# Kernel optimization log

Hardware: AMD Instinct MI355X
Metric: run time of the kernel (lower is better)

## Reference

```python
"""Hybrid streaming-encoder trunk: DEPTH layers, YOCO-style dual path.

Layers [0, DEPTH//2) use mixer A (chunk-causal gated linear attention, GLA);
layers [DEPTH//2, DEPTH) use mixer B (forgetting attention, FoX) reading ONE
shared K/V + forget-gate stream computed from the residual stream right after
the last A layer. Every layer is a macaron block:
  x += 1/2 SwiGLU(rmsnorm(x))
  x += W_out [main-mixer heads | 4 memory cross-attention heads](rmsnorm(x))
  x += 1/2 SwiGLU(rmsnorm(x))
Inputs : x (BATCH, SEQ, D_MODEL), mem (BATCH, 256, D_MODEL), weights.
Output : (BATCH, SEQ, D_MODEL).
"""
import jax, jax.numpy as jnp
from jax import lax
import numpy as np

D_MODEL = 2048
BATCH = 8
SEQ = 4096
DEPTH = 4

CHUNK = 64
Q_BLOCK = 128
HEAD_DIM = 128
MEM_TOKENS = 256
MEM_HEADS = 4
MEM_W = MEM_HEADS * HEAD_DIM
MIX_W = D_MODEL
MAIN_W = MIX_W - MEM_W
GLA_HEADS = 4
GLA_KEY = MAIN_W // 2
GLA_HK = GLA_KEY // GLA_HEADS
GLA_HV = MAIN_W // GLA_HEADS
GLA_GATE_RANK = 16
GLA_GATE_NORMALIZER = 16.0
FOX_HEADS = MAIN_W // HEAD_DIM
D_FF = 256 * ((8 * D_MODEL // 3 + 255) // 256)
A_IN = 2 * GLA_KEY + MAIN_W + GLA_GATE_RANK + MAIN_W + MEM_W
B_IN = 2 * MAIN_W + MEM_W
KV_SHARED = 2 * MAIN_W + FOX_HEADS
EPS = 1e-6


def _rmsnorm(x, g):
    xf = x.astype(jnp.float32)
    y = xf * lax.rsqrt(jnp.mean(xf * xf, axis=-1, keepdims=True) + EPS)
    return (y * g.astype(jnp.float32)).astype(x.dtype)


def _swiglu(h, w1, w3, w2):
    return (jax.nn.silu(h @ w1) * (h @ w3)) @ w2


def _gla_chunk_causal(q, k, v, log_a):
    """Chunk-causal GLA. q,k,log_a: (B,S,H,dk); v: (B,S,H,dv).
    State S_c = diag(prod_chunk a) S_{c-1} + sum_{s in c} (k_s * prod_{s<j<=end} a_j)^T v_s;
    every frame of chunk c reads o_t = q_t S_c (its whole chunk and all earlier ones)."""
    b, s, h, dk = q.shape
    dv = v.shape[-1]
    n = s // CHUNK

    def to_chunks(t):
        return jnp.moveaxis(t.reshape(b, n, CHUNK, h, t.shape[-1]), 1, 0)

    qc, kc, vc = to_chunks(q), to_chunks(k), to_chunks(v)
    cum = jnp.cumsum(to_chunks(log_a), axis=2)
    total = cum[:, :, -1:]
    k_dec = (kc.astype(jnp.float32) * jnp.exp(total - cum)).astype(k.dtype)
    a_chunk = jnp.exp(total[:, :, 0])

    def step(state, inp):
        q_c, k_c, v_c, a_c = inp
        state = a_c[..., None] * state + jnp.einsum(
            'bchk,bchv->bhkv', k_c, v_c, preferred_element_type=jnp.float32)
        out = jnp.einsum('bchk,bhkv->bchv', q_c.astype(jnp.float32), state)
        return state, out.astype(v_c.dtype)

    state0 = jnp.zeros((b, h, dk, dv), jnp.float32)
    _, o = lax.scan(step, state0, (qc, k_dec, vc, a_chunk))
    return jnp.moveaxis(o, 0, 1).reshape(b, s, h, dv)


def _forgetting_attention(q, k, v, cum_log_f):
    """FoX: softmax(q.k/sqrt(d) + c[t] - c[s]) over s <= t, c = cumsum log f.
    q,k,v: (B,S,H,D); cum_log_f: (B,H,S) float32. Swept in 128-query blocks,
    each block reads only the key prefix up to its last query."""
    b, s, h, d = q.shape
    scale = d ** -0.5
    outs = []
    for i in range(s // Q_BLOCK):
        q0 = i * Q_BLOCK
        q1 = q0 + Q_BLOCK
        logits = jnp.einsum('bqhd,bkhd->bhqk', q[:, q0:q1], k[:, :q1],
                            preferred_element_type=jnp.float32) * scale
        logits = logits + cum_log_f[:, :, q0:q1, None] - cum_log_f[:, :, None, :q1]
        causal = (q0 + jnp.arange(Q_BLOCK))[:, None] >= jnp.arange(q1)[None, :]
        p = jax.nn.softmax(jnp.where(causal, logits, -jnp.inf), axis=-1)
        outs.append(jnp.einsum('bhqk,bkhd->bqhd', p.astype(v.dtype), v[:, :q1]))
    return jnp.concatenate(outs, axis=1)


def _memory_attention(qm, mk, mv):
    """Cross-attention into memory tokens. qm: (B,S,Hm,D); mk,mv: (B,M,Hm,D)."""
    logits = jnp.einsum('bshd,bmhd->bhsm', qm, mk,
                        preferred_element_type=jnp.float32) * (qm.shape[-1] ** -0.5)
    p = jax.nn.softmax(logits, axis=-1)
    return jnp.einsum('bhsm,bmhd->bshd', p.astype(mv.dtype), mv)


def setup_inputs(seed: int = 0) -> dict:
    key = jax.random.key(seed)
    ks = jax.random.split(key, 32)
    f32 = jnp.float32
    n_a = DEPTH // 2
    n_b = DEPTH - n_a

    def w(k, shape, fan_in, scale=1.0):
        return jax.random.normal(k, shape, f32) * (scale * fan_in ** -0.5)

    def gain(k, shape):
        return 1.0 + 0.05 * jax.random.normal(k, shape, f32)

    return {
        "x": jax.random.normal(ks[0], (BATCH, SEQ, D_MODEL), f32),
        "mem": jax.random.normal(ks[1], (BATCH, MEM_TOKENS, D_MODEL), f32),
        "ffn_norm": gain(ks[2], (DEPTH, 2, D_MODEL)),
        "ffn_w1": w(ks[3], (DEPTH, 2, D_MODEL, D_FF), D_MODEL),
        "ffn_w3": w(ks[4], (DEPTH, 2, D_MODEL, D_FF), D_MODEL),
        "ffn_w2": w(ks[5], (DEPTH, 2, D_FF, D_MODEL), D_FF),
        "mix_norm": gain(ks[6], (DEPTH, D_MODEL)),
        "mem_norm": gain(ks[7], (DEPTH, D_MODEL)),
        "w_mem_kv": w(ks[8], (DEPTH, D_MODEL, 2 * MEM_W), D_MODEL),
        "mem_q_norm": gain(ks[9], (DEPTH, HEAD_DIM)),
        "mem_k_norm": gain(ks[10], (DEPTH, HEAD_DIM)),
        "w_out": w(ks[11], (DEPTH, MIX_W, D_MODEL), MIX_W),
        "a_w_in": w(ks[12], (n_a, D_MODEL, A_IN), D_MODEL),
        "a_w_gate_up": w(ks[13], (n_a, GLA_GATE_RANK, GLA_KEY), GLA_GATE_RANK),
        "a_b_gate": 0.1 * jax.random.normal(ks[14], (n_a, GLA_KEY), f32),
        "a_out_norm": gain(ks[15], (n_a, GLA_HV)),
        "b_w_in": w(ks[16], (n_b, D_MODEL, B_IN), D_MODEL),
        "b_q_norm": gain(ks[17], (n_b, HEAD_DIM)),
        "kv_norm": gain(ks[18], (D_MODEL,)),
        "w_kv": w(ks[19], (D_MODEL, KV_SHARED), D_MODEL),
        "b_f": jax.random.uniform(ks[20], (FOX_HEADS,), f32, 1.0, 5.0),
        "k_norm": gain(ks[21], (HEAD_DIM,)),
    }


def reference(x, mem, ffn_norm, ffn_w1, ffn_w3, ffn_w2, mix_norm, mem_norm,
              w_mem_kv, mem_q_norm, mem_k_norm, w_out, a_w_in, a_w_gate_up,
              a_b_gate, a_out_norm, b_w_in, b_q_norm, kv_norm, w_kv, b_f, k_norm):
    bsz, seq, _ = x.shape
    n_a = a_w_in.shape[0]
    a_split = list(np.cumsum([GLA_KEY, GLA_KEY, MAIN_W, GLA_GATE_RANK, MAIN_W]))
    b_split = [MAIN_W, 2 * MAIN_W]
    ks_shared = vs_shared = cum_shared = None

    for l in range(DEPTH):
        if l == n_a:
            hs = _rmsnorm(x, kv_norm)
            k_s, v_s, f_s = jnp.split(hs @ w_kv, b_split, axis=-1)
            ks_shared = _rmsnorm(k_s.reshape(bsz, seq, FOX_HEADS, HEAD_DIM), k_norm)
            vs_shared = v_s.reshape(bsz, seq, FOX_HEADS, HEAD_DIM)
            log_f = jax.nn.log_sigmoid((f_s + b_f).astype(jnp.float32))
            cum_shared = jnp.moveaxis(jnp.cumsum(log_f, axis=1), 1, 2)

        x = x + 0.5 * _swiglu(_rmsnorm(x, ffn_norm[l, 0]), ffn_w1[l, 0],
                              ffn_w3[l, 0], ffn_w2[l, 0])

        h = _rmsnorm(x, mix_norm[l])
        if l < n_a:
            q, k, v, lr, g, qm = jnp.split(h @ a_w_in[l], a_split, axis=-1)
            q = q.reshape(bsz, seq, GLA_HEADS, GLA_HK) * (GLA_HK ** -0.5)
            k = k.reshape(bsz, seq, GLA_HEADS, GLA_HK)
            v = v.reshape(bsz, seq, GLA_HEADS, GLA_HV)
            log_a = jax.nn.log_sigmoid(
                (lr @ a_w_gate_up[l] + a_b_gate[l]).astype(jnp.float32)) / GLA_GATE_NORMALIZER
            log_a = log_a.reshape(bsz, seq, GLA_HEADS, GLA_HK)
            o = _gla_chunk_causal(q, k, v, log_a)
            o = _rmsnorm(o, a_out_norm[l]) * jax.nn.silu(g.reshape(bsz, seq, GLA_HEADS, GLA_HV))
        else:
            j = l - n_a
            q, g, qm = jnp.split(h @ b_w_in[j], b_split, axis=-1)
            q = _rmsnorm(q.reshape(bsz, seq, FOX_HEADS, HEAD_DIM), b_q_norm[j])
            o = _forgetting_attention(q, ks_shared, vs_shared, cum_shared)
            o = o * jax.nn.sigmoid(g.reshape(bsz, seq, FOX_HEADS, HEAD_DIM))
        o = o.reshape(bsz, seq, MAIN_W)

        mh = _rmsnorm(mem, mem_norm[l])
        mkv = (mh @ w_mem_kv[l]).reshape(bsz, mem.shape[1], 2, MEM_HEADS, HEAD_DIM)
        mk = _rmsnorm(mkv[:, :, 0], mem_k_norm[l])
        mv = mkv[:, :, 1]
        qm = _rmsnorm(qm.reshape(bsz, seq, MEM_HEADS, HEAD_DIM), mem_q_norm[l])
        mo = _memory_attention(qm, mk, mv).reshape(bsz, seq, MEM_W)

        x = x + jnp.concatenate([o, mo], axis=-1) @ w_out[l]

        x = x + 0.5 * _swiglu(_rmsnorm(x, ffn_norm[l, 1]), ffn_w1[l, 1],
                              ffn_w3[l, 1], ffn_w2[l, 1])
    return x
```

## Files before the change

### kernel.hip

```cpp
#include <hip/hip_runtime.h>
#include <cstdio>
#include <cstdint>
__device__ __forceinline__ int lane_id_v() { int l; asm volatile("v_mbcnt_lo_u32_b32 %0, -1, 0\n\tv_mbcnt_hi_u32_b32 %0, -1, %0" : "=v"(l)); return l; }
namespace pg8 {
#define PG8_LAS __attribute__((address_space(3)))
typedef unsigned short bf16_t;
typedef short bf16x8 __attribute__((ext_vector_type(8)));
typedef float f32x4 __attribute__((ext_vector_type(4)));
typedef unsigned u32x4 __attribute__((ext_vector_type(4)));
constexpr int BM = 256, BK = 64, HALF = 128, HTB = HALF * BK * 2  , STAGE_BYTES = 8 * HTB, NXCD = 8, WGM = 8;

__host__ __device__ __forceinline__ int lds_byte(int r, int c) { const int st = (r >> 4) * 2 + (c >> 5), rr = r & 15, cc = c & 31, ob = rr * 64 + cc * 2; return st * 1024 + (ob ^ (((ob >> 9) & 1) << 5)); }
__host__ __device__ __forceinline__ void stage_rc(int b, int& R, int& C) { const int st = b / 1024, sb = b % 1024, swz = sb ^ (((sb >> 9) & 1) << 5); R = (st >> 1) * 16 + swz / 64; C = (st & 1) * 32 + (swz % 64) / 2; }
__host__ __device__ __forceinline__ int perm32(int rho) { const int n = rho >> 4, i = rho & 15; return 8 * (i >> 2) + 4 * n + (i & 3); }

struct Unit { int pm, pn; };
struct Gemm { const bf16_t* A; const bf16_t* Bt; int M, N, K; };

struct StaticOrder {
    int nM, nN, nwg, G, c;
    __host__ __device__ void init(int M, int N, int G_, int c_) { nM = M / BM; nN = N / BM; nwg = nM * nN; G = G_; c = c_; }
    __host__ __device__ bool next(int i, Unit& u) const {
        const long L = (long)i * G + c; if (L >= nwg) return false;
        int wgid = (int)L; { const int q = nwg / NXCD, r = nwg % NXCD, xcd = wgid % NXCD, off = wgid / NXCD; wgid = (xcd < r ? xcd * (q + 1) : r * (q + 1) + (xcd - r) * q) + off; }
// ... 60 lines not shown
#pragma unroll
            for (int m = 0; m < 4; ++m) ri[ai][m] = t[ai * 64 + m * 16 + fr];
    }
};
struct EpiSwiGLU {
    static constexpr bool PERM = true, AFTER_DRAIN = false;
    bf16_t* O; int ldc; RinvCache rc;
    __device__ __forceinline__ void operator()(const f32x4 (&acc)[2][2][4][2], const Unit& u, int wr, int wc, int fr, int fq) const {
        const int row0 = u.pm * BM + wr * 64 + fr, col0 = u.pn * HALF + wc * 32 + 8 * fq;
        float rit[2][4]; rc.get(rit, u, wr, wc, fr);
#pragma unroll
        for (int ai = 0; ai < 2; ++ai)
#pragma unroll
            for (int m = 0; m < 4; ++m) { bf16_t* rowp = O + (size_t)(row0 + ai * HALF + m * 16) * ldc + col0;
                const float ri = rit[ai][m];
                const f32x4 g0 = acc[ai][0][m][0] * ri, g1 = acc[ai][0][m][1] * ri, u0 = acc[ai][1][m][0] * ri, u1 = acc[ai][1][m][1] * ri;
                u32x4 w;
                w.x = pkbf(silu_f(g0[0]) * u0[0], silu_f(g0[1]) * u0[1]); w.y = pkbf(silu_f(g0[2]) * u0[2], silu_f(g0[3]) * u0[3]);
                w.z = pkbf(silu_f(g1[0]) * u1[0], silu_f(g1[1]) * u1[1]); w.w = pkbf(silu_f(g1[2]) * u1[2], silu_f(g1[3]) * u1[3]);
                *(u32x4*)rowp = w; }
    }
};
typedef unsigned u32x2 __attribute__((ext_vector_type(2)));
struct EpiResAdd {
    static constexpr bool PERM = true, AFTER_DRAIN = false;
    volatile PG8_LAS unsigned* PT; int slot_out, slot_ws; size_t xb_off, ss_off; int ldc; float scale;
    __device__ __forceinline__ void operator()(const f32x4 (&acc)[2][2][4][2], const Unit& u, int wr, int wc, int fr, int fq) const {
        typedef __attribute__((address_space(1))) unsigned char gchar;
        float* out = (float*)(gchar*)(((unsigned long long)__builtin_amdgcn_readfirstlane(PT[2 * slot_out + 1]) << 32) | (unsigned)__builtin_amdgcn_readfirstlane(PT[2 * slot_out]));
        unsigned char* ws = (unsigned char*)(gchar*)(((unsigned long long)__builtin_amdgcn_readfirstlane(PT[2 * slot_ws + 1]) << 32) | (unsigned)__builtin_amdgcn_readfirstlane(PT[2 * slot_ws]));
        const float* base = out; bf16_t* xb = (bf16_t*)(ws + xb_off); float* ss = (float*)(ws + ss_off);
        const int row0 = u.pm * BM + wr * 64 + fr, col0 = u.pn * BM + wc * 32 + 8 * fq;
#pragma unroll
        for (int ai = 0; ai < 2; ++ai) {
            f32x4 b[4][2][2];
#pragma unroll
            for (int m = 0; m < 4; ++m) { const size_t off = (size_t)(row0 + ai * HALF + m * 16) * ldc + col0;
#pragma unroll
                for (int bj = 0; bj < 2; ++bj)
#pragma unroll
                    for (int n = 0; n < 2; ++n) b[m][bj][n] = *(const f32x4*)(base + off + bj * HALF + n * 4); }
#pragma unroll
            for (int m = 0; m < 4; ++m) { const size_t off = (size_t)(row0 + ai * HALF + m * 16) * ldc + col0; float q = 0.f;
#pragma unroll
                for (int bj = 0; bj < 2; ++bj) { const f32x4 x0 = b[m][bj][0] + acc[ai][bj][m][0] * scale, x1 = b[m][bj][1] + acc[ai][bj][m][1] * scale;
                    *(f32x4*)(out + off + bj * HALF) = x0; *(f32x4*)(out + off + bj * HALF + 4) = x1;
                    q += ((x0[0] * x0[0] + x0[1] * x0[1]) + (x0[2] * x0[2] + x0[3] * x0[3])) + ((x1[0] * x1[0] + x1[1] * x1[1]) + (x1[2] * x1[2] + x1[3] * x1[3]));
                    u32x4 w; w.x = pkbf(x0[0], x0[1]); w.y = pkbf(x0[2], x0[3]); w.z = pkbf(x1[0], x1[1]); w.w = pkbf(x1[2], x1[3]); *(u32x4*)(xb + off + bj * HALF) = w; }
                {
                    q += __uint_as_float((unsigned)__builtin_amdgcn_ds_swizzle((int)__float_as_uint(q), (16 << 10) | 0x1f));
                    const auto rr = __builtin_amdgcn_permlane32_swap(__float_as_uint(q), __float_as_uint(q), false, false);
                    q = __uint_as_float(rr[0]) + __uint_as_float(rr[1]);
                    if (fq == 0) atomicAdd((unsigned long long*)ss + row0 + ai * HALF + m * 16, (unsigned long long)(q * 16777216.0f)); } }
            asm volatile("" ::: "memory"); }
    }
};
struct EpiF32 {
    static constexpr bool PERM = false, AFTER_DRAIN = false;
    float* C; int ldc;
    __device__ __forceinline__ void operator()(const f32x4 (&acc)[2][2][4][2], const Unit& u, int wr, int wc, int fr, int fq) const {
        const int row0 = u.pm * BM + wr * 64 + fr, col0 = u.pn * BM + wc * 32 + 4 * fq;
#pragma unroll
        for (int ai = 0; ai < 2; ++ai)
#pragma unroll
            for (int m = 0; m < 4; ++m) { float* rowp = C + (size_t)(row0 + ai * HALF + m * 16) * ldc + col0;
#pragma unroll
                for (int bj = 0; bj < 2; ++bj)
#pragma unroll
                    for (int n = 0; n < 2; ++n) *(f32x4*)(rowp + bj * HALF + n * 16) = acc[ai][bj][m][n]; }
    }
};
struct EpiB16 {
// ... 15 lines not shown
struct EpiKV {
    static constexpr bool PERM = true, AFTER_DRAIN = false;
    bf16_t* O; int ldc; float* F; RinvCache rc;
    __device__ __forceinline__ void operator()(const f32x4 (&acc)[2][2][4][2], const Unit& u, int wr, int wc, int fr, int fq) const {
        const int row0 = u.pm * BM + wr * 64 + fr;
        float rit[2][4]; rc.get(rit, u, wr, wc, fr);
        if (u.pn < 12) {
            const int col0 = u.pn * BM + wc * 32 + 8 * fq;
#pragma unroll
            for (int ai = 0; ai < 2; ++ai)
#pragma unroll
                for (int m = 0; m < 4; ++m) { bf16_t* rowp = O + (size_t)(row0 + ai * HALF + m * 16) * ldc + col0; const float ri = rit[ai][m];
#pragma unroll
                    for (int bj = 0; bj < 2; ++bj) { const f32x4 v0 = acc[ai][bj][m][0] * ri, v1 = acc[ai][bj][m][1] * ri;
                        u32x4 w; w.x = pkbf(v0[0], v0[1]); w.y = pkbf(v0[2], v0[3]); w.z = pkbf(v1[0], v1[1]); w.w = pkbf(v1[2], v1[3]);
                        *(u32x4*)(rowp + bj * HALF) = w; } }
        } else if (wc == 0 && fq < 2) {
#pragma unroll
            for (int ai = 0; ai < 2; ++ai)
#pragma unroll
                for (int m = 0; m < 4; ++m) { float* rowp = F + (size_t)(row0 + ai * HALF + m * 16) * 16 + 8 * fq; const float ri = rit[ai][m];
                    *(f32x4*)(rowp) = acc[ai][0][m][0] * ri; *(f32x4*)(rowp + 4) = acc[ai][0][m][1] * ri; }
        }
    }
};
template <class Epi, class Sched, bool ALIGN_EPI = false, bool SP2 = false>
__device__ __forceinline__ void gemm_phase(PG8_LAS unsigned char* lds, const Gemm g, const Sched& S, const Epi E, const int wave_in) {
    const int tid_l = wave_in * 64 + lane_id_v();
    const int tid = tid_l, wid = wave_in, lane = tid & 63, wr = wid >> 2, wc = wid & 3, fr = lane & 15, fq = lane >> 4;
    const int K = g.K, nt = K / BK;
    unsigned voffA[2], voffB[2];
#pragma unroll
    for (int i = 0; i < 2; ++i) { int R, C; stage_rc(tid * 16 + i * 8192, R, C); const int Rb = Epi::PERM ? ((R & ~31) + perm32(R & 31)) : R;
        voffA[i] = (unsigned)(R * K + C) * 2u; voffB[i] = (unsigned)(Rb * K + C) * 2u; }
    const size_t kstep = (size_t)(BK * 2);
    const size_t hstep = (size_t)HALF * K * 2;
    const size_t tstep = 2 * hstep;
    const unsigned ldsw = (unsigned)wid * 1024u;
    const int aoff = lds_byte(wr * 64 + fr, fq * 8), boff = lds_byte(wc * 32 + fr, fq * 8);
#define PG8_SA(b, h) (((b) * 2 + (h)) * HTB)
#define PG8_SB(b, h) ((4 + (b) * 2 + (h)) * HTB)
#define PG8_STAGE(bufoff, gbase, voff) do { _Pragma("unroll") for (int _i = 0; _i < 2; ++_i) \
        __builtin_amdgcn_global_load_lds((const unsigned*)((const char*)(gbase) + (voff)[_i]), (PG8_LAS unsigned*)(lds + (bufoff) + ldsw + _i * 8192), 16, 0, 0); } while (0)
#define PG8_LDA(dst, b, h) do { _Pragma("unroll") for (int m = 0; m < 4; ++m) _Pragma("unroll") for (int k = 0; k < 2; ++k) dst[m][k] = *(const PG8_LAS bf16x8*)(lds + PG8_SA(b, h) + aoff + m * 2048 + k * 1024); } while (0)
#define PG8_LDB(dst, b, h) do { _Pragma("unroll") for (int n = 0; n < 2; ++n) _Pragma("unroll") for (int k = 0; k < 2; ++k) dst[n][k] = *(const PG8_LAS bf16x8*)(lds + PG8_SB(b, h) + boff + n * 2048 + k * 1024); } while (0)
#define PG8_MMA(ai, bj, At, Bt) do { __builtin_amdgcn_s_setprio(1); _Pragma("unroll") for (int m = 0; m < 4; ++m) _Pragma("unroll") for (int n = 0; n < 2; ++n) _Pragma("unroll") for (int k = 0; k < 2; ++k) \
// ... 314 lines not shown
#define REP_KVG 1
#endif
#ifndef REP_UP
#define REP_UP 1
#endif
#ifndef REP_DN
#define REP_DN 1
#endif
#ifndef REP_IN
#define REP_IN 1
#endif
#ifndef REP_PREP
#define REP_PREP 1
#endif
#ifndef REP_SCAN
#define REP_SCAN 1
#endif
#ifndef REP_ATT
#define REP_ATT 1
#endif
#ifndef REP_OUT
#define REP_OUT 1
#endif
constexpr int NPH = 40;

constexpr int BATCH = 8, SEQ = 4096, DM = 2048, M = BATCH * SEQ, FF = 5632, NUP = 2 * FF, DEPTH = 4;
constexpr int NA = 5888, NB = 3584, NKV = 3328, NMEMW = 4096;
constexpr int A_Q = 0, A_K = 768, A_V = 1536, A_G = 3072, A_QM = 4608, A_GATE = 5120;
constexpr int B_Q = 0, B_G = 1536, B_QM = 3072;
constexpr int MEMT = 256, MROWS = BATCH * MEMT;
constexpr float EPS = 1e-6f;

constexpr size_t MiB = 1u << 20;
constexpr size_t WS_CTL = 0, CTL_ZERO_BYTES = 1 * MiB;
constexpr size_t WS_CB = 1 * MiB, WS_F = 3 * MiB, WS_ACH = 5 * MiB, WS_DSEG = 7 * MiB, WS_MEMB = 8 * MiB, WS_MKVF = 16 * MiB, WS_MK = 48 * MiB, WS_MV = 56 * MiB;
constexpr size_t WS_WUP = 64 * MiB, WS_WDN = 416 * MiB, WS_WAIN = 592 * MiB, WS_WBIN = 638 * MiB, WS_WOUT = 666 * MiB, WS_WKV = 698 * MiB, WS_WMEM = 711 * MiB;
constexpr size_t WS_HMIX = 728 * MiB, WS_ACT = 856 * MiB, WS_KDT = 1224 * MiB, WS_VT = 1272 * MiB, WS_OG = 1368 * MiB, WS_KSVS = 1224 * MiB, WS_FST = 1464 * MiB, WS_QF = 1528 * MiB, WS_XB2 = 1416 * MiB, WS_SS = 1576 * MiB, WS_END = 1580 * MiB;
constexpr size_t SS_BYTES = (size_t)13 * M * 8;
static_assert(WS_WUP + 8 * (size_t)NUP * DM * 2 <= WS_WDN && WS_WDN + 8 * (size_t)DM * FF * 2 <= WS_WAIN && WS_WAIN + 2 * (size_t)NA * DM * 2 <= WS_WBIN && WS_WBIN + 2 * (size_t)NB * DM * 2 <= WS_WOUT &&
              WS_WOUT + 4 * (size_t)DM * DM * 2 <= WS_WKV && WS_WKV + (size_t)NKV * DM * 2 <= WS_WMEM && WS_WMEM + (size_t)NMEMW * DM * 2 <= WS_HMIX && WS_HMIX + (size_t)M * DM * 2 <= WS_ACT &&
              WS_ACT + (size_t)M * NA * 2 <= WS_KDT && WS_KDT + (size_t)2048 * 192 * 64 * 2 <= WS_VT && WS_VT + (size_t)2048 * 384 * 64 * 2 <= WS_OG && WS_OG + (size_t)M * 1536 * 2 <= WS_FST && WS_FST + (size_t)384 * 7 * 24 * 64 * 16 <= WS_QF && WS_QF + (size_t)2048 * 192 * 64 * 2 <= WS_SS && WS_SS + SS_BYTES <= WS_END && WS_XB2 >= WS_KSVS + (size_t)M * 3072 * 2 && WS_XB2 + (size_t)M * DM * 2 <= WS_SS &&
              WS_KSVS + (size_t)M * 3072 * 2 <= WS_END && WS_MKVF + (size_t)MROWS * NMEMW * 4 <= WS_MK && WS_MEMB + (size_t)MROWS * DM * 2 <= WS_MKVF, "d_ws map");
constexpr int CW_TMO = 0, CW_BAR = 4096;
constexpr int RING_BYTES = 131072, LDSCTL_OFF = RING_BYTES, MISC_OFF = LDSCTL_OFF + 320, RTAB_OFF = LDSCTL_OFF + 1024  , LDS_BYTES = 147456;

#define GAS __attribute__((address_space(1)))
#define LAS __attribute__((address_space(3)))
// ... 93 lines not shown
    for (int i = 0; i < 32; ++i) v[i] = src[(size_t)(2 * i) * ldw];
#pragma unroll
    for (int i = 0; i < 32; ++i) g[i] = gain ? gain[k0 + 2 * i + (lane >> 5)] * scale : scale;
#pragma unroll
    for (int i = 0; i < 32; ++i) scr[(2 * i + (lane >> 5)) * 33 + (lane & 31)] = v[i] * g[i];
    LDS_WAIT();
    const int c = lane & 7;
#pragma unroll
    for (int j = 0; j < 4; ++j) { const int n = (lane >> 3) + 8 * j; const LAS float* s = scr + (8 * c) * 33 + n;
        v4u o; o.x = pkbf(s[0 * 33], s[1 * 33]); o.y = pkbf(s[2 * 33], s[3 * 33]); o.z = pkbf(s[4 * 33], s[5 * 33]); o.w = pkbf(s[6 * 33], s[7 * 33]);
        *(v4u*)(Bt + (size_t)(dstrow + n) * K + k0 + 8 * c) = o; }
    LDS_WAIT();
}
__device__ __forceinline__ void rms_row_to_bf16(const float* xrow, bf16* orow, int lane) {
    const f32x4* xr = (const f32x4*)xrow + lane;
    f32x4 v[8]; float s = 0.f;
#pragma unroll
    for (int j = 0; j < 8; ++j) { v[j] = xr[64 * j]; s += (v[j].x * v[j].x + v[j].y * v[j].y) + (v[j].z * v[j].z + v[j].w * v[j].w); }
    const float rinv = 1.0f / sqrtf(wave_sum(s) * (1.0f / DM) + EPS);
    unsigned long long* o8 = (unsigned long long*)orow + lane;
#pragma unroll
    for (int j = 0; j < 8; ++j) o8[64 * j] = (unsigned long long)pkbf(v[j].x * rinv, v[j].y * rinv) | ((unsigned long long)pkbf(v[j].z * rinv, v[j].w * rinv) << 32);
}
__device__ __forceinline__ void xb_row(const float* xrow, float* xcopy, bf16* orow, float* ssrow, int lane) {
    const f32x4* xr = (const f32x4*)xrow + lane;
    f32x4 v[8]; float s = 0.f;
#pragma unroll
    for (int j = 0; j < 8; ++j) { v[j] = xr[64 * j]; s += (v[j].x * v[j].x + v[j].y * v[j].y) + (v[j].z * v[j].z + v[j].w * v[j].w); }
    s = wave_sum(s);
    if (lane == 0) *(unsigned long long*)ssrow = (unsigned long long)(s * 16777216.0f);
    f32x4* xc = (f32x4*)xcopy + lane;
#pragma unroll
    for (int j = 0; j < 8; ++j) xc[64 * j] = v[j];
    unsigned long long* o8 = (unsigned long long*)orow + lane;
#pragma unroll
    for (int j = 0; j < 8; ++j) o8[64 * j] = (unsigned long long)pkbf(v[j].x, v[j].y) | ((unsigned long long)pkbf(v[j].z, v[j].w) << 32);
}
struct InPtrs { const float *x, *mem, *ffn_norm, *w1, *w3, *w2, *mix_norm, *mem_norm, *w_mem_kv, *mem_q_norm, *mem_k_norm, *w_out, *a_w_in, *a_w_gate_up, *a_b_gate, *a_out_norm, *b_w_in, *b_q_norm, *kv_norm, *w_kv, *b_f, *k_norm; };

__device__ __forceinline__ void convert_phase(volatile LAS unsigned* PT, unsigned char* ws, float* xout, LAS unsigned char* lds, int gw, int NGW, int lane, int wave) {
    InPtrs I;
    I.x = ldp(PT, 0); I.mem = ldp(PT, 1); I.ffn_norm = ldp(PT, 2); I.w1 = ldp(PT, 3); I.w3 = ldp(PT, 4); I.w2 = ldp(PT, 5); I.mix_norm = ldp(PT, 6); I.mem_norm = ldp(PT, 7);
    I.w_mem_kv = ldp(PT, 8); I.mem_q_norm = ldp(PT, 9); I.mem_k_norm = ldp(PT, 10); I.w_out = ldp(PT, 11); I.a_w_in = ldp(PT, 12); I.a_w_gate_up = ldp(PT, 13); I.a_b_gate = ldp(PT, 14);
    I.a_out_norm = ldp(PT, 15); I.b_w_in = ldp(PT, 16); I.b_q_norm = ldp(PT, 17); I.kv_norm = ldp(PT, 18); I.w_kv = ldp(PT, 19); I.b_f = ldp(PT, 20); I.k_norm = ldp(PT, 21);
    LAS float* scr = (LAS float*)(lds + wave * 16384);
    bf16* WUP = (bf16*)(ws + WS_WUP); bf16* WDN = (bf16*)(ws + WS_WDN); bf16* WAIN = (bf16*)(ws + WS_WAIN); bf16* WBIN = (bf16*)(ws + WS_WBIN);
    bf16* WOUT = (bf16*)(ws + WS_WOUT); bf16* WKV = (bf16*)(ws + WS_WKV); bf16* WMEM = (bf16*)(ws + WS_WMEM);
    constexpr int IT_W1 = 8 * 32 * 176, IT_W2 = 8 * 88 * 64, IT_A = 2 * 32 * 160, IT_B = 2 * 32 * 112, IT_O = 4 * 32 * 64, IT_KV = 32 * 96, IT_MEM = 4 * 32 * 32;
    constexpr int IT_TOTAL = 2 * IT_W1 + IT_W2 + IT_A + IT_B + IT_O + IT_KV + IT_MEM;
    for (int it = gw; it < IT_TOTAL; it += NGW) {
        int r = it;
        if (r < 2 * IT_W1) { const int which = r / IT_W1; r -= which * IT_W1; const int mat = r / (32 * 176); r -= mat * (32 * 176); const int kb = r / 176, nb = r % 176; const int j0 = 32 * nb;
            cvt_item((which ? I.w3 : I.w1) + (size_t)mat * DM * FF, FF, j0, I.ffn_norm + mat * DM, 1.f, WUP + (size_t)mat * NUP * DM, DM, 256 * (j0 / 128) + which * 128 + (j0 % 128), 64 * kb, scr, lane); continue; }
        r -= 2 * IT_W1;
        if (r < IT_W2) { const int mat = r / (88 * 64); r -= mat * (88 * 64); const int kb = r / 64, nb = r % 64;
            cvt_item(I.w2 + (size_t)mat * FF * DM, DM, 32 * nb, nullptr, 1.f, WDN + (size_t)mat * DM * FF, FF, 32 * nb, 64 * kb, scr, lane); continue; }
// ... 13 lines not shown
        { const int l = r / (32 * 32); r -= l * (32 * 32); const int kb = r / 32, nb = r % 32;
            cvt_item(I.w_mem_kv + (size_t)l * DM * 1024, 1024, 32 * nb, I.mem_norm + l * DM, 1.f, WMEM, DM, l * 1024 + 32 * nb, 64 * kb, scr, lane); }
    }
    const int gtid = gw * 64 + lane, NT = NGW * 64;
    for (int idx = gtid; idx < 2 * 768 * 256; idx += NT) { const int l = idx / (768 * 256); const int rem = idx - l * (768 * 256); const int n = rem >> 8, k0 = (rem & 255) * 8;
        float a[8];
#pragma unroll
        for (int j = 0; j < 8; ++j) a[j] = 0.f;
        const float* win = I.a_w_in + (size_t)l * DM * 5136 + (size_t)k0 * 5136 + 3072; const float* wg = I.a_w_gate_up + (size_t)l * 16 * 768 + n;
#pragma unroll
        for (int rr = 0; rr < 16; ++rr) { const float g = wg[rr * 768];
#pragma unroll
            for (int j = 0; j < 8; ++j) a[j] += win[(size_t)j * 5136 + rr] * g; }
        const float* gn = I.mix_norm + l * DM + k0;
        v4u o; o.x = pkbf(a[0] * gn[0], a[1] * gn[1]); o.y = pkbf(a[2] * gn[2], a[3] * gn[3]); o.z = pkbf(a[4] * gn[4], a[5] * gn[5]); o.w = pkbf(a[6] * gn[6], a[7] * gn[7]);
        *(v4u*)(WAIN + (size_t)l * NA * DM + (size_t)(A_GATE + n) * DM + k0) = o; }
    for (int idx = gtid; idx < 256 * 256; idx += NT) { const int n = idx >> 8, k0 = (idx & 255) * 8;
        float a[8];
#pragma unroll
        for (int j = 0; j < 8; ++j) a[j] = (n < 12) ? I.w_kv[(size_t)(k0 + j) * 3084 + 3072 + n] * I.kv_norm[k0 + j] : 0.f;
        v4u o; o.x = pkbf(a[0], a[1]); o.y = pkbf(a[2], a[3]); o.z = pkbf(a[4], a[5]); o.w = pkbf(a[6], a[7]);
        *(v4u*)(WKV + (size_t)(3072 + n) * DM + k0) = o; }
    for (int m = gw; m < MROWS; m += NGW) rms_row_to_bf16(I.mem + (size_t)m * DM, (bf16*)(ws + WS_MEMB) + (size_t)m * DM, lane);
    for (int m = gw; m < M; m += NGW) xb_row(I.x + (size_t)m * DM, xout + (size_t)m * DM, (bf16*)(ws + WS_HMIX) + (size_t)m * DM, (float*)(ws + WS_SS) + 2 * (size_t)m, lane);
}
__device__ __forceinline__ void hn_pass(bf16* buf, int pitch, int col0, int nheads, const float* gain, int gw, int NGW, int lane) {
    const int l16 = lane & 15; const int ntask4 = M * nheads / 4;
    f32x4 g0 = *(const f32x4*)(gain + 8 * l16), g1 = *(const f32x4*)(gain + 8 * l16 + 4);
    for (int t4 = gw; t4 < ntask4; t4 += NGW) { const int t = t4 * 4 + (lane >> 4); const int row = t / nheads, hh = t - row * nheads;
        bf16* p = buf + (size_t)row * pitch + col0 + hh * 128 + 8 * l16;
        const v4u w = *(const v4u*)p;
        float x[8] = {bf_lo(w.x), bf_hi(w.x), bf_lo(w.y), bf_hi(w.y), bf_lo(w.z), bf_hi(w.z), bf_lo(w.w), bf_hi(w.w)};
        float ss = 0.f;
#pragma unroll
        for (int e = 0; e < 8; ++e) ss += x[e] * x[e];
        ss += XCH1(ss); ss += XCH2(ss); ss += XCH4(ss); ss += XCH8(ss);
        const float rinv = 1.0f / sqrtf(ss * (1.0f / 128.f) + EPS);
        v4u o; o.x = pkbf(x[0] * rinv * g0[0], x[1] * rinv * g0[1]); o.y = pkbf(x[2] * rinv * g0[2], x[3] * rinv * g0[3]);
        o.z = pkbf(x[4] * rinv * g1[0], x[5] * rinv * g1[1]); o.w = pkbf(x[6] * rinv * g1[2], x[7] * rinv * g1[3]);
        *(v4u*)p = o; }
}
__device__ __forceinline__ void mkmv_pass(const float* MKVF, bf16* MK, bf16* MV, const float* mem_k_norm, int gw, int NGW, int lane) {
    const int l16 = lane & 15;
    for (int t4 = gw; t4 < MROWS * 32 / 4; t4 += NGW) { const int t = t4 * 4 + (lane >> 4); const int row = t >> 5, rem = t & 31; const int l = rem >> 3, kv = (rem >> 2) & 1, hh = rem & 3;
        const float* src = MKVF + (size_t)row * NMEMW + l * 1024 + kv * 512 + hh * 128 + 8 * l16;
        const f32x4 a = *(const f32x4*)src, b = *(const f32x4*)(src + 4);
        float ss = (a.x * a.x + a.y * a.y) + (a.z * a.z + a.w * a.w) + (b.x * b.x + b.y * b.y) + (b.z * b.z + b.w * b.w);
// ... 235 lines not shown

    int pc = 0;
#define PH_ON (pc >= lo && pc < hi)
#define PH_END do { if (use_bar && pc >= lo && pc + 1 < hi) { XcdBarrier bb; bb.bar = (unsigned*)((unsigned char*)PTR(PT_WS) + WS_CTL) + CW_BAR; bb.x = bar.x; bb.st = MISC + 8; bb.wave = wave; xcd_barrier(bb); } ++pc; } while (0)
#define WSP ((unsigned char*)PTR(PT_WS))
#define PH_BEGIN if (PH_ON) { const int lane = lane_id(); const int gwp = launder_s(gw), vcup = launder_s(vcu), bxp = launder_s(bx), wavep = launder_s(wave); unsigned char* ws = WSP; (void)lane; (void)gwp; (void)vcup; (void)bxp; (void)wavep;
#define XOUT ((float*)PTR(PT_OUT))

    PH_BEGIN
#ifndef DBG_NO_CVT
        for (int rep = 0; rep < REP_CVT; ++rep) convert_phase(PT, ws, XOUT, lds, gwp, NGW, lane, wavep);
#endif
    }
    PH_END;
    PH_BEGIN pg8::Gemm g{(const bf16*)(ws + WS_MEMB), (const bf16*)(ws + WS_WMEM), MROWS, NMEMW, DM}; pg8::StaticOrder S; S.init(MROWS, NMEMW, G, bxp);
        pg8::EpiF32 E{(float*)(ws + WS_MKVF), NMEMW};
        for (int rep = 0; rep < REP_MEMG; ++rep) pg8::gemm_phase<pg8::EpiF32, pg8::StaticOrder, true, true>(lds, g, S, E, wavep); }
    PH_END;

    for (int l = 0; l < DEPTH; ++l) {
        for (int sub = 0; sub < 2; ++sub) {
            const int mat = l * 2 + sub;
            if (l == 2 && sub == 0) {
                PH_BEGIN pg8::Gemm g{(const bf16*)(ws + WS_HMIX), (const bf16*)(ws + WS_WKV), M, NKV, DM}; pg8::StaticOrder S; S.init(M, NKV, G, bxp);
                    pg8::EpiKV E{(bf16*)(ws + WS_KSVS), 3072, (float*)(ws + WS_F), pg8::RinvCache{(const float*)(ws + WS_SS) + (size_t)6 * M * 2, (LAS float*)(lds + RTAB_OFF), -1}};
                    for (int rep = 0; rep < REP_KVG; ++rep) pg8::gemm_phase<pg8::EpiKV, pg8::StaticOrder, true, true>(lds, g, S, E, wavep); }
                PH_END;
                PH_BEGIN hn_pass((bf16*)(ws + WS_KSVS), 3072, 0, 12, PTR(21), gwp, NGW, lane);
#ifndef DBG_NO_CUM
                    fox_cumsum((const float*)(ws + WS_F), PTR(20), (float*)(ws + WS_CB), gwp, NGW, lane);
#endif
                    }
                PH_END;
            }
            PH_BEGIN if (l == 0 && sub == 0) mkmv_pass((const float*)(ws + WS_MKVF), (bf16*)(ws + WS_MK), (bf16*)(ws + WS_MV), PTR(10), gwp, NGW, lane);
                pg8::Gemm g{(const bf16*)(ws + (sub ? WS_XB2 : WS_HMIX)), (const bf16*)(ws + WS_WUP) + (size_t)mat * NUP * DM, M, NUP, DM}; pg8::StaticOrder S; S.init(M, NUP, G, bxp);
                pg8::EpiSwiGLU E{(bf16*)(ws + WS_ACT), FF, pg8::RinvCache{(const float*)(ws + WS_SS) + (size_t)(3 * l + 2 * sub) * M * 2, (LAS float*)(lds + RTAB_OFF), -1}};
                for (int rep = 0; rep < REP_UP; ++rep) pg8::gemm_phase<pg8::EpiSwiGLU, pg8::StaticOrder, true, true>(lds, g, S, E, wavep); }
            PH_END;
            PH_BEGIN pg8::Gemm g{(const bf16*)(ws + WS_ACT), (const bf16*)(ws + WS_WDN) + (size_t)mat * DM * FF, M, DM, FF}; pg8::StaticOrder S; S.init(M, DM, G, bxp);
                float* X = XOUT;
                const int ssid = (l == DEPTH - 1 && sub == 1) ? 12 : (sub ? 3 * (l + 1) : 3 * l + 1);
                { pg8::EpiResAdd E{PT, PT_OUT, PT_WS, WS_HMIX, WS_SS + (size_t)ssid * M * 8, DM, 0.5f};
                  pg8::gemm_phase<pg8::EpiResAdd, pg8::StaticOrder, true, true>(lds, g, S, E, wavep); }
#if REP_DN > 1
                for (int rep = 1; rep < REP_DN; ++rep) { pg8::EpiResAdd E{PT, PT_OUT, PT_WS, WS_XB2, WS_SS + (size_t)12 * M * 8, DM, 0.f}; pg8::gemm_phase<pg8::EpiResAdd, pg8::StaticOrder, true, true>(lds, g, S, E, wavep); }
#endif
                }
            PH_END;
            if (sub == 0) {
                const int np = l < 2 ? NA : NB;
                PH_BEGIN const bf16* wt = l < 2 ? (const bf16*)(ws + WS_WAIN) + (size_t)l * NA * DM : (const bf16*)(ws + WS_WBIN) + (size_t)(l - 2) * NB * DM;
                    pg8::Gemm g{(const bf16*)(ws + WS_HMIX), wt, M, np, DM}; pg8::StaticOrder S; S.init(M, np, G, bxp);
                    pg8::EpiB16 E{(bf16*)(ws + WS_ACT), np, pg8::RinvCache{(const float*)(ws + WS_SS) + (size_t)(3 * l + 1) * M * 2, (LAS float*)(lds + RTAB_OFF), -1}};
                    for (int rep = 0; rep < REP_IN; ++rep) pg8::gemm_phase<pg8::EpiB16, pg8::StaticOrder, true, true>(lds, g, S, E, wavep); }
                PH_END;
                if (l < 2) {
                    PH_BEGIN
#ifndef DBG_NO_PREP
                        for (int rep = 0; rep < REP_PREP; ++rep) gla_prep((const bf16*)(ws + WS_ACT), PTR(14) + l * 768, (bf16*)(ws + WS_KDT), (bf16*)(ws + WS_VT), (bf16*)(ws + WS_QF), (float*)(ws + WS_ACH), gwp, NGW, lane);
#endif
                        hn_pass((bf16*)(ws + WS_ACT), NA, A_QM, 4, PTR(9) + l * 128, gwp, NGW, lane); }
                    PH_END;
                    PH_BEGIN
                        for (int rep = 0; rep < REP_SCAN; ++rep) gla_seg_states((const bf16*)(ws + WS_KDT), (const bf16*)(ws + WS_VT), (const float*)(ws + WS_ACH), (float*)(ws + WS_FST), (float*)(ws + WS_DSEG), gwp, NGW, lane);
                    }
                    PH_END;
                    PH_BEGIN
                        for (int rep = 0; rep < REP_SCAN; ++rep) gla_seg_outputs((const bf16*)(ws + WS_QF), (const bf16*)(ws + WS_KDT), (const bf16*)(ws + WS_VT), (const float*)(ws + WS_ACH), (const float*)(ws + WS_FST), (const float*)(ws + WS_DSEG), (bf16*)(ws + WS_OG), gwp, NGW, lane);
                    }
                    PH_END;
                } else {
                    PH_BEGIN
                        hn_pass((bf16*)(ws + WS_ACT), NB, B_Q, 12, PTR(17) + (l - 2) * 128, gwp, NGW, lane); hn_pass((bf16*)(ws + WS_ACT), NB, B_QM, 4, PTR(9) + l * 128, gwp, NGW, lane); }
                    PH_END;
                }
                PH_BEGIN
                    if (l < 2) gla_post((const bf16*)(ws + WS_OG), (const bf16*)(ws + WS_ACT), PTR(15) + l * 384, (bf16*)(ws + WS_HMIX), gwp, NGW, lane);
                    AttCfg c; c.PROJ = (const bf16*)(ws + WS_ACT); c.KSVS = (const bf16*)(ws + WS_KSVS); c.CB = (const float*)(ws + WS_CB); c.MK = (const bf16*)(ws + WS_MK) + (size_t)l * MROWS * 512; c.MV = (const bf16*)(ws + WS_MV) + (size_t)l * MROWS * 512;
                    c.MIX = (bf16*)(ws + WS_HMIX); c.np = np; c.qmcol = l < 2 ? A_QM : B_QM; c.fox = l >= 2; c.vcu = vcup; c.G = G;
                    __syncthreads();
#ifndef DBG_NO_ATT
                    for (int rep = 0; rep < REP_ATT; ++rep) att_phase(c, (char*)lds_raw, wavep);
#endif
                    }
                PH_END;
                PH_BEGIN pg8::Gemm g{(const bf16*)(ws + WS_HMIX), (const bf16*)(ws + WS_WOUT) + (size_t)l * DM * DM, M, DM, DM}; pg8::StaticOrder S; S.init(M, DM, G, bxp);
                    float* X = XOUT;
                    { pg8::EpiResAdd E{PT, PT_OUT, PT_WS, WS_XB2, WS_SS + (size_t)(3 * l + 2) * M * 8, DM, 1.0f};
                      pg8::gemm_phase<pg8::EpiResAdd, pg8::StaticOrder, true, true>(lds, g, S, E, wavep); }
#if REP_OUT > 1
                    for (int rep = 1; rep < REP_OUT; ++rep) { pg8::EpiResAdd E{PT, PT_OUT, PT_WS, WS_XB2, WS_SS + (size_t)12 * M * 8, DM, 0.f}; pg8::gemm_phase<pg8::EpiResAdd, pg8::StaticOrder, true, true>(lds, g, S, E, wavep); }
#endif
                    }
                PH_END;
            }
        }
    }
#undef PH_ON
#undef PH_END
#undef WSP
#undef PH_BEGIN
#undef XOUT
}

extern "C" void kernel_launch(void* const* d_in, const int* in_sizes, int n_in, void* d_out, int out_size, void* d_ws, size_t ws_size, hipStream_t stream) {
    static int grid = 0;
    if (grid == 0) {
        if (n_in != 22 || in_sizes[0] != M * DM || out_size != M * DM || ws_size < WS_END) { fprintf(stderr, "kernel_launch: unexpected shapes (n_in %d, in0 %d, out %d, ws %zu < %zu); nothing launched\n", n_in, n_in > 0 ? in_sizes[0] : -1, out_size, ws_size, (size_t)WS_END); grid = -1; return; }
        int dev = 0, cus = 0, per_cu = 0;
        if (hipGetDevice(&dev) != hipSuccess || hipDeviceGetAttribute(&cus, hipDeviceAttributeMultiprocessorCount, dev) != hipSuccess) { fprintf(stderr, "kernel_launch: device query failed\n"); grid = -1; return; }
        if (hipFuncSetAttribute((const void*)mega_fwd, hipFuncAttributeMaxDynamicSharedMemorySize, LDS_BYTES) != hipSuccess) { fprintf(stderr, "kernel_launch: hipFuncSetAttribute failed\n"); grid = -1; return; }
        if (hipOccupancyMaxActiveBlocksPerMultiprocessor(&per_cu, (const void*)mega_fwd, NWAVES * 64, LDS_BYTES) != hipSuccess || per_cu < 1)
            fprintf(stderr, "kernel_launch: note: occupancy query reports %d workgroups per CU\n", per_cu);
        (void)hipGetLastError();
// ... 15 lines not shown
```

Before: 21.82 ms.

## Keep residual stream in bf16 in output buffer, drop fp32 residual round trips

The residual stream is now stored as bf16 inside the output buffer instead of as fp32 plus a separate bf16 copy. GEMM epilogues read and write bf16 residuals, and only the final down-projection writes the fp32 output. This halves residual read/write traffic per residual add, removes the fp32 copy in the prologue, and lets the next GEMM read its A operand straight from that buffer. It also adds an optional row-split of the FFN phases, which is off by default. The cost is extra rounding of the residual to bf16 at each layer, which may change accuracy.

```diff
diff --git a/kernel.hip b/kernel.hip
--- a/kernel.hip
+++ b/kernel.hip
@@ -106,32 +106,34 @@
     }
 };
 typedef unsigned u32x2 __attribute__((ext_vector_type(2)));
-struct EpiResAdd {
+template <bool FINAL> struct EpiRes {
     static constexpr bool PERM = true, AFTER_DRAIN = false;
-    volatile PG8_LAS unsigned* PT; int slot_out, slot_ws; size_t xb_off, ss_off; int ldc; float scale;
+    volatile PG8_LAS unsigned* PT; int slot_out, slot_ws; size_t base_off, out_off, ss_off; int base_in_ws, out_in_ws; float scale; int row_base;
     __device__ __forceinline__ void operator()(const f32x4 (&acc)[2][2][4][2], const Unit& u, int wr, int wc, int fr, int fq) const {
         typedef __attribute__((address_space(1))) unsigned char gchar;
-        float* out = (float*)(gchar*)(((unsigned long long)__builtin_amdgcn_readfirstlane(PT[2 * slot_out + 1]) << 32) | (unsigned)__builtin_amdgcn_readfirstlane(PT[2 * slot_out]));
+        unsigned char* dout = (unsigned char*)(gchar*)(((unsigned long long)__builtin_amdgcn_readfirstlane(PT[2 * slot_out + 1]) << 32) | (unsigned)__builtin_amdgcn_readfirstlane(PT[2 * slot_out]));
         unsigned char* ws = (unsigned char*)(gchar*)(((unsigned long long)__builtin_amdgcn_readfirstlane(PT[2 * slot_ws + 1]) << 32) | (unsigned)__builtin_amdgcn_readfirstlane(PT[2 * slot_ws]));
-        const float* base = out; bf16_t* xb = (bf16_t*)(ws + xb_off); float* ss = (float*)(ws + ss_off);
-        const int row0 = u.pm * BM + wr * 64 + fr, col0 = u.pn * BM + wc * 32 + 8 * fq;
+        const bf16_t* base = (const bf16_t*)(base_in_ws ? ws + base_off : dout); bf16_t* outb = (bf16_t*)(out_in_ws ? ws + out_off : dout); float* outf = (float*)dout; float* ss = (float*)(ws + ss_off);
+        constexpr int ldc = 2048;
+        const int row0 = row_base + u.pm * BM + wr * 64 + fr, col0 = u.pn * BM + wc * 32 + 8 * fq;
 #pragma unroll
         for (int ai = 0; ai < 2; ++ai) {
-            f32x4 b[4][2][2];
+            u32x4 b[4][2];
 #pragma unroll
             for (int m = 0; m < 4; ++m) { const size_t off = (size_t)(row0 + ai * HALF + m * 16) * ldc + col0;
 #pragma unroll
-                for (int bj = 0; bj < 2; ++bj)
-#pragma unroll
-                    for (int n = 0; n < 2; ++n) b[m][bj][n] = *(const f32x4*)(base + off + bj * HALF + n * 4); }
+                for (int bj = 0; bj < 2; ++bj) b[m][bj] = *(const u32x4*)(base + off + bj * HALF); }
 #pragma unroll
             for (int m = 0; m < 4; ++m) { const size_t off = (size_t)(row0 + ai * HALF + m * 16) * ldc + col0; float q = 0.f;
 #pragma unroll
-                for (int bj = 0; bj < 2; ++bj) { const f32x4 x0 = b[m][bj][0] + acc[ai][bj][m][0] * scale, x1 = b[m][bj][1] + acc[ai][bj][m][1] * scale;
-                    *(f32x4*)(out + off + bj * HALF) = x0; *(f32x4*)(out + off + bj * HALF + 4) = x1;
-                    q += ((x0[0] * x0[0] + x0[1] * x0[1]) + (x0[2] * x0[2] + x0[3] * x0[3])) + ((x1[0] * x1[0] + x1[1] * x1[1]) + (x1[2] * x1[2] + x1[3] * x1[3]));
-                    u32x4 w; w.x = pkbf(x0[0], x0[1]); w.y = pkbf(x0[2], x0[3]); w.z = pkbf(x1[0], x1[1]); w.w = pkbf(x1[2], x1[3]); *(u32x4*)(xb + off + bj * HALF) = w; }
-                {
+                for (int bj = 0; bj < 2; ++bj) { const u32x4 r = b[m][bj];
+                    f32x4 x0 = {__uint_as_float(r.x << 16), __uint_as_float(r.x & 0xffff0000u), __uint_as_float(r.y << 16), __uint_as_float(r.y & 0xffff0000u)};
+                    f32x4 x1 = {__uint_as_float(r.z << 16), __uint_as_float(r.z & 0xffff0000u), __uint_as_float(r.w << 16), __uint_as_float(r.w & 0xffff0000u)};
+                    x0 = x0 + acc[ai][bj][m][0] * scale; x1 = x1 + acc[ai][bj][m][1] * scale;
+                    if (FINAL) { *(f32x4*)(outf + off + bj * HALF) = x0; *(f32x4*)(outf + off + bj * HALF + 4) = x1; }
+                    else { q += ((x0[0] * x0[0] + x0[1] * x0[1]) + (x0[2] * x0[2] + x0[3] * x0[3])) + ((x1[0] * x1[0] + x1[1] * x1[1]) + (x1[2] * x1[2] + x1[3] * x1[3]));
+                        u32x4 w; w.x = pkbf(x0[0], x0[1]); w.y = pkbf(x0[2], x0[3]); w.z = pkbf(x1[0], x1[1]); w.w = pkbf(x1[2], x1[3]); *(u32x4*)(outb + off + bj * HALF) = w; } }
+                if (!FINAL) {
                     q += __uint_as_float((unsigned)__builtin_amdgcn_ds_swizzle((int)__float_as_uint(q), (16 << 10) | 0x1f));
                     const auto rr = __builtin_amdgcn_permlane32_swap(__float_as_uint(q), __float_as_uint(q), false, false);
                     q = __uint_as_float(rr[0]) + __uint_as_float(rr[1]);
@@ -193,6 +195,22 @@
                 for (int m = 0; m < 4; ++m) { float* rowp = F + (size_t)(row0 + ai * HALF + m * 16) * 16 + 8 * fq; const float ri = rit[ai][m];
                     *(f32x4*)(rowp) = acc[ai][0][m][0] * ri; *(f32x4*)(rowp + 4) = acc[ai][0][m][1] * ri; }
         }
+    }
+};
+
+struct EpiDummy {
+    static constexpr bool PERM = true, AFTER_DRAIN = false;
+    bf16_t* O; int ldc;
+    __device__ __forceinline__ void operator()(const f32x4 (&acc)[2][2][4][2], const Unit& u, int wr, int wc, int fr, int fq) const {
+        const int row0 = u.pm * BM + wr * 64 + fr, col0 = u.pn * BM + wc * 32 + 8 * fq;
+#pragma unroll
+        for (int ai = 0; ai < 2; ++ai)
+#pragma unroll
+            for (int m = 0; m < 4; ++m) { bf16_t* rowp = O + (size_t)(row0 + ai * HALF + m * 16) * ldc + col0;
+#pragma unroll
+                for (int bj = 0; bj < 2; ++bj) { const f32x4 v0 = acc[ai][bj][m][0], v1 = acc[ai][bj][m][1];
+                    u32x4 w; w.x = pkbf(v0[0], v0[1]); w.y = pkbf(v0[2], v0[3]); w.z = pkbf(v1[0], v1[1]); w.w = pkbf(v1[2], v1[3]);
+                    *(u32x4*)(rowp + bj * HALF) = w; } }
     }
 };
 template <class Epi, class Sched, bool ALIGN_EPI = false, bool SP2 = false>
@@ -553,7 +571,10 @@
 #ifndef REP_OUT
 #define REP_OUT 1
 #endif
-constexpr int NPH = 40;
+#ifndef FFN_SPLIT
+#define FFN_SPLIT 1
+#endif
+constexpr int NPH = 24 + 16 * FFN_SPLIT;
 
 constexpr int BATCH = 8, SEQ = 4096, DM = 2048, M = BATCH * SEQ, FF = 5632, NUP = 2 * FF, DEPTH = 4;
 constexpr int NA = 5888, NB = 3584, NKV = 3328, NMEMW = 4096;
@@ -693,16 +714,13 @@
 #pragma unroll
     for (int j = 0; j < 8; ++j) o8[64 * j] = (unsigned long long)pkbf(v[j].x * rinv, v[j].y * rinv) | ((unsigned long long)pkbf(v[j].z * rinv, v[j].w * rinv) << 32);
 }
-__device__ __forceinline__ void xb_row(const float* xrow, float* xcopy, bf16* orow, float* ssrow, int lane) {
+__device__ __forceinline__ void xb_row(const float* xrow, bf16* orow, float* ssrow, int lane) {
     const f32x4* xr = (const f32x4*)xrow + lane;
     f32x4 v[8]; float s = 0.f;
 #pragma unroll
     for (int j = 0; j < 8; ++j) { v[j] = xr[64 * j]; s += (v[j].x * v[j].x + v[j].y * v[j].y) + (v[j].z * v[j].z + v[j].w * v[j].w); }
     s = wave_sum(s);
     if (lane == 0) *(unsigned long long*)ssrow = (unsigned long long)(s * 16777216.0f);
-    f32x4* xc = (f32x4*)xcopy + lane;
-#pragma unroll
-    for (int j = 0; j < 8; ++j) xc[64 * j] = v[j];
     unsigned long long* o8 = (unsigned long long*)orow + lane;
 #pragma unroll
     for (int j = 0; j < 8; ++j) o8[64 * j] = (unsigned long long)pkbf(v[j].x, v[j].y) | ((unsigned long long)pkbf(v[j].z, v[j].w) << 32);
@@ -762,7 +780,7 @@
         v4u o; o.x = pkbf(a[0], a[1]); o.y = pkbf(a[2], a[3]); o.z = pkbf(a[4], a[5]); o.w = pkbf(a[6], a[7]);
         *(v4u*)(WKV + (size_t)(3072 + n) * DM + k0) = o; }
     for (int m = gw; m < MROWS; m += NGW) rms_row_to_bf16(I.mem + (size_t)m * DM, (bf16*)(ws + WS_MEMB) + (size_t)m * DM, lane);
-    for (int m = gw; m < M; m += NGW) xb_row(I.x + (size_t)m * DM, xout + (size_t)m * DM, (bf16*)(ws + WS_HMIX) + (size_t)m * DM, (float*)(ws + WS_SS) + 2 * (size_t)m, lane);
+    for (int m = gw; m < M; m += NGW) xb_row(I.x + (size_t)m * DM, (bf16*)xout + (size_t)m * DM, (float*)(ws + WS_SS) + 2 * (size_t)m, lane);
 }
 __device__ __forceinline__ void hn_pass(bf16* buf, int pitch, int col0, int nheads, const float* gain, int gw, int NGW, int lane) {
     const int l16 = lane & 15; const int ntask4 = M * nheads / 4;
@@ -1044,7 +1062,7 @@
         for (int sub = 0; sub < 2; ++sub) {
             const int mat = l * 2 + sub;
             if (l == 2 && sub == 0) {
-                PH_BEGIN pg8::Gemm g{(const bf16*)(ws + WS_HMIX), (const bf16*)(ws + WS_WKV), M, NKV, DM}; pg8::StaticOrder S; S.init(M, NKV, G, bxp);
+                PH_BEGIN pg8::Gemm g{(const bf16*)XOUT, (const bf16*)(ws + WS_WKV), M, NKV, DM}; pg8::StaticOrder S; S.init(M, NKV, G, bxp);
                     pg8::EpiKV E{(bf16*)(ws + WS_KSVS), 3072, (float*)(ws + WS_F), pg8::RinvCache{(const float*)(ws + WS_SS) + (size_t)6 * M * 2, (LAS float*)(lds + RTAB_OFF), -1}};
                     for (int rep = 0; rep < REP_KVG; ++rep) pg8::gemm_phase<pg8::EpiKV, pg8::StaticOrder, true, true>(lds, g, S, E, wavep); }
                 PH_END;
@@ -1055,25 +1073,32 @@
                     }
                 PH_END;
             }
-            PH_BEGIN if (l == 0 && sub == 0) mkmv_pass((const float*)(ws + WS_MKVF), (bf16*)(ws + WS_MK), (bf16*)(ws + WS_MV), PTR(10), gwp, NGW, lane);
-                pg8::Gemm g{(const bf16*)(ws + (sub ? WS_XB2 : WS_HMIX)), (const bf16*)(ws + WS_WUP) + (size_t)mat * NUP * DM, M, NUP, DM}; pg8::StaticOrder S; S.init(M, NUP, G, bxp);
-                pg8::EpiSwiGLU E{(bf16*)(ws + WS_ACT), FF, pg8::RinvCache{(const float*)(ws + WS_SS) + (size_t)(3 * l + 2 * sub) * M * 2, (LAS float*)(lds + RTAB_OFF), -1}};
+            for (int part = 0; part < FFN_SPLIT; ++part) {
+            constexpr int MP = M / FFN_SPLIT; const size_t r0 = (size_t)part * MP;
+            PH_BEGIN if (l == 0 && sub == 0 && part == 0) mkmv_pass((const float*)(ws + WS_MKVF), (bf16*)(ws + WS_MK), (bf16*)(ws + WS_MV), PTR(10), gwp, NGW, lane);
+                const bf16* resA = (l == DEPTH - 1 && sub == 1) ? (const bf16*)(ws + WS_XB2) : (const bf16*)XOUT;
+                pg8::Gemm g{resA + r0 * DM, (const bf16*)(ws + WS_WUP) + (size_t)mat * NUP * DM, MP, NUP, DM}; pg8::StaticOrder S; S.init(MP, NUP, G, bxp);
+                pg8::EpiSwiGLU E{(bf16*)(ws + WS_ACT) + r0 * FF, FF, pg8::RinvCache{(const float*)(ws + WS_SS) + ((size_t)(3 * l + 2 * sub) * M + r0) * 2, (LAS float*)(lds + RTAB_OFF), -1}};
                 for (int rep = 0; rep < REP_UP; ++rep) pg8::gemm_phase<pg8::EpiSwiGLU, pg8::StaticOrder, true, true>(lds, g, S, E, wavep); }
             PH_END;
-            PH_BEGIN pg8::Gemm g{(const bf16*)(ws + WS_ACT), (const bf16*)(ws + WS_WDN) + (size_t)mat * DM * FF, M, DM, FF}; pg8::StaticOrder S; S.init(M, DM, G, bxp);
-                float* X = XOUT;
-                const int ssid = (l == DEPTH - 1 && sub == 1) ? 12 : (sub ? 3 * (l + 1) : 3 * l + 1);
-                { pg8::EpiResAdd E{PT, PT_OUT, PT_WS, WS_HMIX, WS_SS + (size_t)ssid * M * 8, DM, 0.5f};
-                  pg8::gemm_phase<pg8::EpiResAdd, pg8::StaticOrder, true, true>(lds, g, S, E, wavep); }
+            PH_BEGIN pg8::Gemm g{(const bf16*)(ws + WS_ACT) + r0 * FF, (const bf16*)(ws + WS_WDN) + (size_t)mat * DM * FF, MP, DM, FF}; pg8::StaticOrder S; S.init(MP, DM, G, bxp);
+                const int ssid = sub ? 3 * (l + 1) : 3 * l + 1;
+                if (l == DEPTH - 1 && sub == 1) {
+                    pg8::EpiRes<true> E{PT, PT_OUT, PT_WS, WS_XB2, 0, WS_SS + (size_t)12 * M * 8, 1, 0, 0.5f, (int)r0};
+                    pg8::gemm_phase<pg8::EpiRes<true>, pg8::StaticOrder, true, true>(lds, g, S, E, wavep);
+                } else {
+                    pg8::EpiRes<false> E{PT, PT_OUT, PT_WS, 0, 0, WS_SS + (size_t)ssid * M * 8, 0, 0, 0.5f, (int)r0};
+                    pg8::gemm_phase<pg8::EpiRes<false>, pg8::StaticOrder, true, true>(lds, g, S, E, wavep); }
 #if REP_DN > 1
-                for (int rep = 1; rep < REP_DN; ++rep) { pg8::EpiResAdd E{PT, PT_OUT, PT_WS, WS_XB2, WS_SS + (size_t)12 * M * 8, DM, 0.f}; pg8::gemm_phase<pg8::EpiResAdd, pg8::StaticOrder, true, true>(lds, g, S, E, wavep); }
+                for (int rep = 1; rep < REP_DN; ++rep) { pg8::EpiDummy E{(bf16*)(ws + WS_HMIX) + r0 * DM, DM}; pg8::gemm_phase<pg8::EpiDummy, pg8::StaticOrder, true, true>(lds, g, S, E, wavep); }
 #endif
                 }
             PH_END;
+            }
             if (sub == 0) {
                 const int np = l < 2 ? NA : NB;
                 PH_BEGIN const bf16* wt = l < 2 ? (const bf16*)(ws + WS_WAIN) + (size_t)l * NA * DM : (const bf16*)(ws + WS_WBIN) + (size_t)(l - 2) * NB * DM;
-                    pg8::Gemm g{(const bf16*)(ws + WS_HMIX), wt, M, np, DM}; pg8::StaticOrder S; S.init(M, np, G, bxp);
+                    pg8::Gemm g{(const bf16*)XOUT, wt, M, np, DM}; pg8::StaticOrder S; S.init(M, np, G, bxp);
                     pg8::EpiB16 E{(bf16*)(ws + WS_ACT), np, pg8::RinvCache{(const float*)(ws + WS_SS) + (size_t)(3 * l + 1) * M * 2, (LAS float*)(lds + RTAB_OFF), -1}};
                     for (int rep = 0; rep < REP_IN; ++rep) pg8::gemm_phase<pg8::EpiB16, pg8::StaticOrder, true, true>(lds, g, S, E, wavep); }
                 PH_END;
@@ -1108,11 +1133,10 @@
                     }
                 PH_END;
                 PH_BEGIN pg8::Gemm g{(const bf16*)(ws + WS_HMIX), (const bf16*)(ws + WS_WOUT) + (size_t)l * DM * DM, M, DM, DM}; pg8::StaticOrder S; S.init(M, DM, G, bxp);
-                    float* X = XOUT;
-                    { pg8::EpiResAdd E{PT, PT_OUT, PT_WS, WS_XB2, WS_SS + (size_t)(3 * l + 2) * M * 8, DM, 1.0f};
-                      pg8::gemm_phase<pg8::EpiResAdd, pg8::StaticOrder, true, true>(lds, g, S, E, wavep); }
+                    { pg8::EpiRes<false> E{PT, PT_OUT, PT_WS, 0, WS_XB2, WS_SS + (size_t)(3 * l + 2) * M * 8, 0, l == DEPTH - 1 ? 1 : 0, 1.0f, 0};
+                      pg8::gemm_phase<pg8::EpiRes<false>, pg8::StaticOrder, true, true>(lds, g, S, E, wavep); }
 #if REP_OUT > 1
-                    for (int rep = 1; rep < REP_OUT; ++rep) { pg8::EpiResAdd E{PT, PT_OUT, PT_WS, WS_XB2, WS_SS + (size_t)12 * M * 8, DM, 0.f}; pg8::gemm_phase<pg8::EpiResAdd, pg8::StaticOrder, true, true>(lds, g, S, E, wavep); }
+                    for (int rep = 1; rep < REP_OUT; ++rep) { pg8::EpiDummy E{(bf16*)(ws + WS_ACT), DM}; pg8::gemm_phase<pg8::EpiDummy, pg8::StaticOrder, true, true>(lds, g, S, E, wavep); }
 #endif
                     }
                 PH_END;
```

Result: faster. 20.64 ms (-5.4%).
